# Kernel optimization log

Measured on AMD Instinct MI355X. Metric: run time of the kernel, lower is better.

## Reference

```python
"""Hybrid bidirectional encoder trunk: DEPTH layers, each a Conformer-style macaron layer with
sandwich RMSNorm around every sub-layer and a Hymba-style parallel-head-group token mixer.

Layer l:
  x = x + 1/2 * PostNorm(SwiGLU_1(PreNorm(x)))
  x = x +       PostNorm(Mix(PreNorm(x)))
  x = x + 1/2 * PostNorm(SwiGLU_2(PreNorm(x)))
Mix: one combined input projection -> [group A | group B]
  group A: global bidirectional GQA, per-head RMS-normalised q/k, 2-D axial rotary (row/col of a
           GRID_W-wide token grid), swept in 128-query blocks
  group B: windowed bidirectional GQA (|t-s| <= 128), ALiBi distance penalty, learned per-head sink
           logit, computed in banded 128-blocks
  per-group output RMSNorm, concat, one output projection.
The same parameters run two request batches:
  x_prompt (BATCH, SEQ, D_MODEL) -> y_prompt (BATCH, SEQ, D_MODEL)
  x_sample (DEC_BATCH, DEC_SEQ, D_MODEL) -> y_sample (DEC_BATCH, DEC_SEQ, D_MODEL)
Per-layer parameters are stacked along a leading DEPTH axis.
"""
import jax, jax.numpy as jnp
from jax import lax
import numpy as np

D_MODEL = 1024
BATCH = 2
SEQ = 16384
DEPTH = 2
DEC_BATCH = 2
DEC_SEQ = 8192

HEAD_DIM = 64
A_Q_HEADS = 8
A_KV_HEADS = 2
B_Q_HEADS = 8
B_KV_HEADS = 2
A_WIDTH = A_Q_HEADS * HEAD_DIM
B_WIDTH = B_Q_HEADS * HEAD_DIM
MIX_WIDTH = A_WIDTH + B_WIDTH
A_KV_WIDTH = A_KV_HEADS * HEAD_DIM
B_KV_WIDTH = B_KV_HEADS * HEAD_DIM
IN_WIDTH = A_WIDTH + 2 * A_KV_WIDTH + B_WIDTH + 2 * B_KV_WIDTH
D_FF = 2816
GRID_W = 64
ROPE_THETA = 10000.0
WINDOW = 128
Q_BLOCK = 128
NORM_EPS = 1e-6
FFN_RESID = 0.5
ATTN_SCALE = HEAD_DIM ** -0.5


def rms_norm(x, g):
    xf = x.astype(jnp.float32)
    y = xf * lax.rsqrt(jnp.mean(xf * xf, axis=-1, keepdims=True) + NORM_EPS)
    return (y * g.astype(jnp.float32)).astype(x.dtype)


def swiglu(x, w_gate, w_up, w_down):
    return (jax.nn.silu(x @ w_gate) * (x @ w_up)) @ w_down


def axial_rope_tables(seq_len):
    n_rows = seq_len // GRID_W
    row = jnp.repeat(jnp.arange(n_rows, dtype=jnp.float32), GRID_W)
    col = jnp.tile(jnp.arange(GRID_W, dtype=jnp.float32), n_rows)
    n_freq = HEAD_DIM // 4
    inv_freq = ROPE_THETA ** (-jnp.arange(n_freq, dtype=jnp.float32) / n_freq)
    ang = jnp.concatenate([row[:, None] * inv_freq[None, :], col[:, None] * inv_freq[None, :]], axis=-1)
    return jnp.cos(ang), jnp.sin(ang)


def apply_rope(x, cos, sin):
    b, s, h, d = x.shape
    xf = x.astype(jnp.float32).reshape(b, s, h, d // 2, 2)
    x0, x1 = xf[..., 0], xf[..., 1]
    c = cos[None, :, None, :]
    sn = sin[None, :, None, :]
    out = jnp.stack([x0 * c - x1 * sn, x0 * sn + x1 * c], axis=-1)
    return out.reshape(b, s, h, d).astype(x.dtype)


def alibi_slopes():
    return 2.0 ** (-8.0 * jnp.arange(1, B_Q_HEADS + 1, dtype=jnp.float32) / B_Q_HEADS)


def global_attention(q, k, v):
    b, s, hq, d = q.shape
    hkv = k.shape[2]
    g = hq // hkv
    nblk = s // Q_BLOCK
    qb = (q * ATTN_SCALE).reshape(b, nblk, Q_BLOCK, hkv, g, d).transpose(1, 0, 2, 3, 4, 5)

    def one_block(qi):
        sc = jnp.einsum('bqhgd,bshd->bhgqs', qi, k, preferred_element_type=jnp.float32)
        p = jax.nn.softmax(sc, axis=-1)
        return jnp.einsum('bhgqs,bshd->bqhgd', p.astype(v.dtype), v)

    o = lax.map(one_block, qb)
    return o.transpose(1, 0, 2, 3, 4, 5).reshape(b, s, hq * d)


def window_attention(q, k, v, sink, slopes):
    b, s, hq, d = q.shape
    hkv = k.shape[2]
    g = hq // hkv
    nblk = s // Q_BLOCK
    pad = ((0, 0), (WINDOW, WINDOW), (0, 0), (0, 0))
    kp = jnp.pad(k, pad).reshape(b, nblk + 2, Q_BLOCK, hkv, d)
    vp = jnp.pad(v, pad).reshape(b, nblk + 2, Q_BLOCK, hkv, d)
    kband = jnp.concatenate([kp[:, :-2], kp[:, 1:-1], kp[:, 2:]], axis=2)
    vband = jnp.concatenate([vp[:, :-2], vp[:, 1:-1], vp[:, 2:]], axis=2)
    qb = (q * ATTN_SCALE).reshape(b, nblk, Q_BLOCK, hkv, g, d)
    sc = jnp.einsum('bnqhgd,bnkhd->bnhgqk', qb, kband, preferred_element_type=jnp.float32)
    blk = jnp.arange(nblk)[:, None] * Q_BLOCK
    qpos = blk + jnp.arange(Q_BLOCK)[None, :]
    kpos = blk - WINDOW + jnp.arange(3 * Q_BLOCK)[None, :]
    dist = jnp.abs(qpos[:, :, None] - kpos[:, None, :])
    valid = (dist <= WINDOW) & (kpos >= 0)[:, None, :] & (kpos < s)[:, None, :]
    m_h = slopes.reshape(hkv, g)[None, None, :, :, None, None]
    sc = sc - m_h * dist.astype(jnp.float32)[None, :, None, None, :, :]
    sc = jnp.where(valid[None, :, None, None, :, :], sc, -jnp.inf)
    sink_l = sink.astype(jnp.float32).reshape(hkv, g)[None, None, :, :, None, None]
    mx = jnp.maximum(jnp.max(sc, axis=-1, keepdims=True), sink_l)
    e = jnp.exp(sc - mx)
    p = e / (jnp.sum(e, axis=-1, keepdims=True) + jnp.exp(sink_l - mx))
    o = jnp.einsum('bnhgqk,bnkhd->bnqhgd', p.astype(v.dtype), vband)
    return o.reshape(b, s, hq * d)


def token_mixer(h, w_in, a_q_norm, a_k_norm, b_sink, a_out_norm, b_out_norm, w_out, cos, sin, slopes):
    b, s, _ = h.shape
    proj = h @ w_in
    offs = np.cumsum([A_WIDTH, A_KV_WIDTH, A_KV_WIDTH, B_WIDTH, B_KV_WIDTH]).tolist()
    qa, ka, va, qb, kb, vb = jnp.split(proj, offs, axis=-1)
    qa = qa.reshape(b, s, A_Q_HEADS, HEAD_DIM)
    ka = ka.reshape(b, s, A_KV_HEADS, HEAD_DIM)
    va = va.reshape(b, s, A_KV_HEADS, HEAD_DIM)
    qa = apply_rope(rms_norm(qa, a_q_norm), cos, sin)
    ka = apply_rope(rms_norm(ka, a_k_norm), cos, sin)
    oa = global_attention(qa, ka, va)
    qb = qb.reshape(b, s, B_Q_HEADS, HEAD_DIM)
    kb = kb.reshape(b, s, B_KV_HEADS, HEAD_DIM)
    vb = vb.reshape(b, s, B_KV_HEADS, HEAD_DIM)
    ob = window_attention(qb, kb, vb, b_sink, slopes)
    merged = jnp.concatenate([rms_norm(oa, a_out_norm), rms_norm(ob, b_out_norm)], axis=-1)
    return merged @ w_out


def encoder_trunk(x, ffn1_pre, ffn1_post, ffn1_w_gate, ffn1_w_up, ffn1_w_down,
                  mix_pre, mix_post, w_in, a_q_norm, a_k_norm, b_sink, a_out_norm, b_out_norm, w_out,
                  ffn2_pre, ffn2_post, ffn2_w_gate, ffn2_w_up, ffn2_w_down):
    seq_len = x.shape[1]
    cos, sin = axial_rope_tables(seq_len)
    slopes = alibi_slopes()
    for l in range(DEPTH):
        h = swiglu(rms_norm(x, ffn1_pre[l]), ffn1_w_gate[l], ffn1_w_up[l], ffn1_w_down[l])
        x = x + FFN_RESID * rms_norm(h, ffn1_post[l])
        h = token_mixer(rms_norm(x, mix_pre[l]), w_in[l], a_q_norm[l], a_k_norm[l], b_sink[l],
                        a_out_norm[l], b_out_norm[l], w_out[l], cos, sin, slopes)
        x = x + rms_norm(h, mix_post[l])
        h = swiglu(rms_norm(x, ffn2_pre[l]), ffn2_w_gate[l], ffn2_w_up[l], ffn2_w_down[l])
        x = x + FFN_RESID * rms_norm(h, ffn2_post[l])
    return x


def setup_inputs(seed: int = 0) -> dict:
    key = jax.random.key(seed)
    ks = jax.random.split(key, 24)
    f32 = jnp.float32

    def nrm(k, shape, scale):
        return jax.random.normal(k, shape, f32) * scale

    def gain(k, n):
        return jnp.ones((DEPTH, n), f32) + 0.05 * jax.random.normal(k, (DEPTH, n), f32)

    return {
        "x_prompt": jax.random.normal(ks[0], (BATCH, SEQ, D_MODEL), f32),
        "x_sample": jax.random.normal(ks[1], (DEC_BATCH, DEC_SEQ, D_MODEL), f32),
        "ffn1_pre": gain(ks[2], D_MODEL),
        "ffn1_post": gain(ks[3], D_MODEL),
        "ffn1_w_gate": nrm(ks[4], (DEPTH, D_MODEL, D_FF), D_MODEL ** -0.5),
        "ffn1_w_up": nrm(ks[5], (DEPTH, D_MODEL, D_FF), D_MODEL ** -0.5),
        "ffn1_w_down": nrm(ks[6], (DEPTH, D_FF, D_MODEL), D_FF ** -0.5),
        "mix_pre": gain(ks[7], D_MODEL),
        "mix_post": gain(ks[8], D_MODEL),
        "w_in": nrm(ks[9], (DEPTH, D_MODEL, IN_WIDTH), D_MODEL ** -0.5),
        "a_q_norm": gain(ks[10], HEAD_DIM),
        "a_k_norm": gain(ks[11], HEAD_DIM),
        "b_sink": nrm(ks[12], (DEPTH, B_Q_HEADS), 0.5),
        "a_out_norm": gain(ks[13], A_WIDTH),
        "b_out_norm": gain(ks[14], B_WIDTH),
        "w_out": nrm(ks[15], (DEPTH, MIX_WIDTH, D_MODEL), MIX_WIDTH ** -0.5),
        "ffn2_pre": gain(ks[16], D_MODEL),
        "ffn2_post": gain(ks[17], D_MODEL),
        "ffn2_w_gate": nrm(ks[18], (DEPTH, D_MODEL, D_FF), D_MODEL ** -0.5),
        "ffn2_w_up": nrm(ks[19], (DEPTH, D_MODEL, D_FF), D_MODEL ** -0.5),
        "ffn2_w_down": nrm(ks[20], (DEPTH, D_FF, D_MODEL), D_FF ** -0.5),
    }


def reference(x_prompt, x_sample, ffn1_pre, ffn1_post, ffn1_w_gate, ffn1_w_up, ffn1_w_down,
              mix_pre, mix_post, w_in, a_q_norm, a_k_norm, b_sink, a_out_norm, b_out_norm, w_out,
              ffn2_pre, ffn2_post, ffn2_w_gate, ffn2_w_up, ffn2_w_down):
    y_prompt = encoder_trunk(x_prompt, ffn1_pre, ffn1_post, ffn1_w_gate, ffn1_w_up, ffn1_w_down,
                             mix_pre, mix_post, w_in, a_q_norm, a_k_norm, b_sink, a_out_norm, b_out_norm, w_out,
                             ffn2_pre, ffn2_post, ffn2_w_gate, ffn2_w_up, ffn2_w_down)
    y_sample = encoder_trunk(x_sample, ffn1_pre, ffn1_post, ffn1_w_gate, ffn1_w_up, ffn1_w_down,
                             mix_pre, mix_post, w_in, a_q_norm, a_k_norm, b_sink, a_out_norm, b_out_norm, w_out,
                             ffn2_pre, ffn2_post, ffn2_w_gate, ffn2_w_up, ffn2_w_down)
    return (y_prompt, y_sample)
```

## Files before the change

kernel.hip:

```cpp
#include <hip/hip_runtime.h>
#include <cstdio>
#include <cstdint>
#ifndef PG8_WGM
#define PG8_WGM 8
#endif
namespace pg8 {
#define PG8_LAS __attribute__((address_space(3)))
typedef unsigned short bf16_t;
typedef short bf16x8 __attribute__((ext_vector_type(8)));
typedef float f32x4 __attribute__((ext_vector_type(4)));
typedef unsigned u32x4 __attribute__((ext_vector_type(4)));
constexpr int BM = 256, BK = 64, HALF = 128, HTB = HALF * BK * 2  , STAGE_BYTES = 8 * HTB, NXCD = 8, WGM = PG8_WGM;

__host__ __device__ __forceinline__ int lds_byte(int r, int c) { const int st = (r >> 4) * 2 + (c >> 5), rr = r & 15, cc = c & 31, ob = rr * 64 + cc * 2; return st * 1024 + (ob ^ (((ob >> 9) & 1) << 5)); }
__host__ __device__ __forceinline__ void stage_rc(int b, int& R, int& C) { const int st = b / 1024, sb = b % 1024, swz = sb ^ (((sb >> 9) & 1) << 5); R = (st >> 1) * 16 + swz / 64; C = (st & 1) * 32 + (swz % 64) / 2; }
__host__ __device__ __forceinline__ int perm32(int rho) { const int n = rho >> 4, i = rho & 15; return 8 * (i >> 2) + 4 * n + (i & 3); }

struct Unit { int pm, pn; };
struct Gemm { const bf16_t* A; const bf16_t* Bt; int M, N, K; };

struct StaticOrder {
    int nM, nN, nwg, G, c, nfull, rev;
    __host__ __device__ void init(int M, int N, int G_, int c_, bool half_tail = false, bool rev_ = false) { nM = M / BM; nN = N / BM; nwg = nM * nN; G = G_; c = c_; nfull = nwg; rev = rev_ ? 1 : 0;
        if (half_tail) { const int f = (nwg / G) * G; if ((G & 1) == 0 && (nwg - f) * 2 == G) nfull = f; } }
// ... 292 lines not shown
                    for (int k = 0; k < 2; ++k) At[m][k] = *(const PG8_LAS bf16x8*)(lds + so + aoff + m * 2048 + k * 1024);
                PG8_WAIT_L(0);
                PG8_MMA(0, 0, At, B0); PG8_MMA(0, 1, At, B1);
                st = (st == 2) ? 0 : st + 1;
            }
            PG8_BAR;
#undef HS_STAGE
            E.half(acc, hu, hh, wr, wc, fr, fq);
        }
    }
#undef PG8_SA
#undef PG8_SB
#undef PG8_STAGE
#undef PG8_LDA
#undef PG8_LDB
#undef PG8_MMA
#undef PG8_WAIT_V
#undef PG8_WAIT_L
#undef PG8_BAR
#undef PG8_SCHED
}
}

#ifndef PG8_SP2
#define PG8_SP2 true
#endif
#ifndef PG8_ALIGN
#define PG8_ALIGN true
#endif
#include <hip/hip_bf16.h>
#include <cmath>
namespace attn_body {
using bf16=__hip_bfloat16;
using bf16x8=__attribute__((ext_vector_type(8)))short;
using s16x4=__attribute__((ext_vector_type(4)))short;
using f32x16=__attribute__((ext_vector_type(16)))float;
using u32x4=__attribute__((ext_vector_type(4)))unsigned;
constexpr int D=64,PITCH=1536,OPITCH=1024;
constexpr int NW=8,QBLK=32,QB=QBLK*NW,KVBLK=64;
__device__ __forceinline__ int crow(int r,int hi){return (r&3)+8*(r>>2)+4*hi;}
#define SBAR() __builtin_amdgcn_sched_barrier(0)
__device__ __forceinline__ void cmask(f32x16&p0,f32x16&p1,int jb,int qrel,int hi){
  const float NEG=-INFINITY; int kb=64*jb+4*hi;
  #pragma unroll
  for(int r=0;r<16;++r){int kv=kb+(r&3)+8*(r>>2); if(kv>qrel)p0[r]=NEG; if(kv+32>qrel)p1[r]=NEG;}
}

__device__ __forceinline__ void wmask(f32x16&p0,f32x16&p1,float fb,float slope2){
  const float NEG=-INFINITY;
  #pragma unroll
  for(int r=0;r<16;++r){ const float c=(float)((r&3)+8*(r>>2)); const float a0=__builtin_fabsf(fb-c), a1=__builtin_fabsf(fb-c-32.f);
    p0[r]=(a0<=128.f)?(p0[r]-slope2*a0):NEG; p1[r]=(a1<=128.f)?(p1[r]-slope2*a1):NEG; }
}
constexpr int NSLOT=3, SLOTB=8192;
constexpr int LDS_K=0, LDS_V=NSLOT*SLOTB, LDS_WS=2*NSLOT*SLOTB, LDS_OST=LDS_WS+NW*64*4, LDS_BYTES=LDS_OST+NW*4096;
constexpr float C2=0.125f*1.4426950408889634f;
__device__ __forceinline__ void glds16(const void*gsrc,unsigned lds_dst){unsigned keep;
  asm volatile("s_mov_b32 %0, m0\n\ts_mov_b32 m0, %2\n\ts_nop 0\n\tglobal_load_lds_dwordx4 %1, off\n\ts_mov_b32 m0, %0":"=&s"(keep):"v"(gsrc),"s"(lds_dst):"memory");}
__device__ __forceinline__ float max3f(float a,float b,float c){float r;asm("v_max3_f32 %0, %1, %2, %3":"=v"(r):"v"(a),"v"(b),"v"(c));return r;}
__device__ __forceinline__ float max2f(float a,float b){float r;asm("v_max_f32_e32 %0, %1, %2":"=v"(r):"v"(a),"v"(b));return r;}
__device__ __forceinline__ float fadd_s(float a,float b){float r;asm("v_add_f32_e32 %0, %1, %2":"=v"(r):"v"(a),"v"(b));return r;}
__device__ __forceinline__ float fsub_s(float a,float b){float r;asm("v_sub_f32_e32 %0, %1, %2":"=v"(r):"v"(a),"v"(b));return r;}
typedef float f32x2_t __attribute__((ext_vector_type(2))); typedef __bf16 bf16x2_t __attribute__((ext_vector_type(2)));
__device__ __forceinline__ unsigned cvtpk_s(float lo,float hi){f32x2_t v={lo,hi};bf16x2_t b=__builtin_convertvector(v,bf16x2_t);return __builtin_bit_cast(unsigned,b);}
#define WAIT_BAR(N) asm volatile("s_waitcnt vmcnt(" #N ") lgkmcnt(0)\n\ts_barrier":::"memory")

__device__ __forceinline__ void qkt(f32x16&p0,f32x16&p1,const char*Kslot,const bf16x8*qr,const f32x16&negm,int r32,int hi){
  const char*kb=Kslot+hi*1024+r32*16;
  #pragma unroll
  for(int d0=0;d0<4;++d0){
    const bf16x8 b0=*reinterpret_cast<const bf16x8*>(kb+d0*2048);
    const bf16x8 b1=*reinterpret_cast<const bf16x8*>(kb+d0*2048+512);
    if(d0==0){p0=__builtin_amdgcn_mfma_f32_32x32x16_bf16(b0,qr[0],negm,0,0,0);p1=__builtin_amdgcn_mfma_f32_32x32x16_bf16(b1,qr[0],negm,0,0,0);}
    else{p0=__builtin_amdgcn_mfma_f32_32x32x16_bf16(b0,qr[d0],p0,0,0,0);p1=__builtin_amdgcn_mfma_f32_32x32x16_bf16(b1,qr[d0],p1,0,0,0);}}
}
typedef __attribute__((address_space(3))) const char* lds_cptr;
typedef short v4i16_t __attribute__((ext_vector_type(4)));
__device__ __forceinline__ void kload8(bf16x8*kf,lds_cptr kp){
  kf[0]=*(const __attribute__((address_space(3))) bf16x8*)(kp);      kf[1]=*(const __attribute__((address_space(3))) bf16x8*)(kp+512);
  kf[2]=*(const __attribute__((address_space(3))) bf16x8*)(kp+2048); kf[3]=*(const __attribute__((address_space(3))) bf16x8*)(kp+2560);
  kf[4]=*(const __attribute__((address_space(3))) bf16x8*)(kp+4096); kf[5]=*(const __attribute__((address_space(3))) bf16x8*)(kp+4608);
  kf[6]=*(const __attribute__((address_space(3))) bf16x8*)(kp+6144); kf[7]=*(const __attribute__((address_space(3))) bf16x8*)(kp+6656);
}
__device__ __forceinline__ void kload2(bf16x8*kf,lds_cptr kp,int j){ kf[2*j]=*(const __attribute__((address_space(3))) bf16x8*)(kp+j*2048); kf[2*j+1]=*(const __attribute__((address_space(3))) bf16x8*)(kp+j*2048+512); }
__device__ __forceinline__ s16x4 vtr(lds_cptr p){ return __builtin_bit_cast(s16x4,__builtin_amdgcn_ds_read_tr16_b64_v4i16((__attribute__((address_space(3))) v4i16_t*)p)); }
__device__ __forceinline__ float rowmax(const f32x16&p0,const f32x16&p1){
  float a=max3f(p0[0],p0[1],p1[0]),b=max3f(p0[2],p0[3],p1[1]);a=max3f(a,p1[2],p1[3]);
  #pragma unroll
  for(int r=4;r<16;r+=4){a=max3f(a,p0[r],p0[r+1]);b=max3f(b,p0[r+2],p0[r+3]);a=max3f(a,p1[r],p1[r+1]);b=max3f(b,p1[r+2],p1[r+3]);}
  const float m=max2f(a,b);
  auto rr=__builtin_amdgcn_permlane32_swap(__float_as_uint(m),__float_as_uint(m),false,false);
  return max2f(__uint_as_float(rr[0]),__uint_as_float(rr[1]));
}
__device__ __forceinline__ void pv(f32x16*o,int vb,bf16x8 pa0,bf16x8 pa1,bf16x8 pa2,bf16x8 pa3){
  #pragma unroll
  for(int d0=0;d0<2;++d0){s16x4 lo[4],hi[4];
    #pragma unroll
    for(int ks=0;ks<4;++ks){
      asm volatile("ds_read_b64_tr_b16 %0,%1 offset:%c2":"=&v"(lo[ks]):"v"(vb),"i"(d0*4096+ks*1024):"memory");
      asm volatile("ds_read_b64_tr_b16 %0,%1 offset:%c2":"=&v"(hi[ks]):"v"(vb),"i"(d0*4096+ks*1024+512):"memory");}
    asm volatile("s_waitcnt lgkmcnt(0)":::"memory");SBAR();
    #define PK(k) (bf16x8){lo[k][0],lo[k][1],lo[k][2],lo[k][3],hi[k][0],hi[k][1],hi[k][2],hi[k][3]}
    o[d0]=__builtin_amdgcn_mfma_f32_32x32x16_bf16(pa0,PK(0),o[d0],0,0,0);
    o[d0]=__builtin_amdgcn_mfma_f32_32x32x16_bf16(pa1,PK(1),o[d0],0,0,0);
    o[d0]=__builtin_amdgcn_mfma_f32_32x32x16_bf16(pa2,PK(2),o[d0],0,0,0);
    o[d0]=__builtin_amdgcn_mfma_f32_32x32x16_bf16(pa3,PK(3),o[d0],0,0,0);
    #undef PK
  }
}
#ifndef ATTN_STORE16
#define ATTN_STORE16(p,v) (*(u32x4*)(p)=(v))
#endif
template<int MODE,int THRL,bool NOMAX> __device__ __forceinline__ void attn_unit(const bf16*Qs,const bf16*__restrict__ Ks,const bf16*__restrict__ Vs,bf16*Os,int S,int q0,float sink2,float slope2,float*ssq,char*shm,int tid_in){
  int tid_=tid_in; asm volatile("":"+v"(tid_)); const int tid=tid_,lane=tid&63,r32=lane&31,hi=lane>>5; const int wid=__builtin_amdgcn_readfirstlane(tid>>6);
  int kt0=0,kend=S/KVBLK;
  if(MODE==1){ kt0=(q0>=128?(q0-128):0)/KVBLK; const int ke=q0+QB+128; kend=(ke<S?ke:S)/KVBLK; }
  const bf16*Qw=Qs+(long)(q0+wid*QBLK)*PITCH;
  const bf16*Kh=Ks+(long)kt0*KVBLK*PITCH,*Vh=Vs+(long)kt0*KVBLK*PITCH;
  const unsigned lds0=(unsigned)(uintptr_t)shm;
  float*wsf=(float*)(shm+LDS_WS)+wid*64;
  const bf16*ksrc=Kh+(long)lane*PITCH+wid*8;
  const bf16*vsrc=Vh+(long)(16*(wid&3)+(lane>>2))*PITCH+(wid>>2)*32+(lane&3)*8;
  const unsigned kdst=lds0+LDS_K+wid*1024, vdst=lds0+LDS_V+wid*1024;
  #define DMA_K(t,slot) glds16(ksrc+(long)(t)*KVBLK*PITCH,(unsigned)__builtin_amdgcn_readfirstlane(kdst+(slot)))
  #define DMA_V(t,slot) glds16(vsrc+(long)(t)*KVBLK*PITCH,(unsigned)__builtin_amdgcn_readfirstlane(vdst+(slot)))
  const int vb0=(int)(lds0+LDS_V)+((lane>>4)&1)*32+(lane&3)*8+(4*hi+((lane&15)>>2))*64;
  const char*Kbase=shm+LDS_K; bf16x8 kf[8];
  const lds_cptr shm3=(lds_cptr)shm; const lds_cptr kp0=shm3+LDS_K+hi*1024+r32*16; const lds_cptr vp0=shm3+LDS_V+((lane>>4)&1)*32+(lane&3)*8+(4*hi+((lane&15)>>2))*64;
  const int NT=kend-kt0;
  DMA_K(0,0);DMA_V(0,0);DMA_K(1,SLOTB);
  bf16x8 qr[4];
  #pragma unroll
  for(int d0=0;d0<4;++d0)qr[d0]=*reinterpret_cast<const bf16x8*>(&Qw[(long)r32*PITCH+d0*16+hi*8]);
  float mhat=0.f,l_reg=0.f;f32x16 o[2];o[0]=f32x16{};o[1]=f32x16{};f32x16 negm=f32x16{};
  if(MODE==1){ mhat=sink2; l_reg=(hi==0)?1.f:0.f;
    #pragma unroll
    for(int r=0;r<16;++r)negm[r]=-sink2; }
  if(!NOMAX)asm volatile("":"+v"(negm));
  f32x16 lsum=f32x16{}; bf16x8 onesv;
  #pragma unroll
  for(int i_=0;i_<8;++i_)onesv[i_]=(short)0x3F80;
  asm volatile("":"+v"(onesv));
  const int qrel=wid*QBLK+r32;
  const int qk0=q0+qrel-kt0*KVBLK-4*hi;
  #define CMASK(P0,P1,t) do{ if(MODE==1) wmask(P0,P1,(float)(qk0-(t)*KVBLK),slope2); }while(0)
  bool resc=false;
  #define START(P0,P1) do{ resc=false; if(!NOMAX){ const float rm=rowmax(P0,P1); \
    if(MODE==0 || __any(rm>(float)THRL)) { const float dl=(MODE==0)?rm:__builtin_fmaxf(rm,0.f); mhat=fadd_s(mhat,dl); if(MODE==1) l_reg*=__builtin_amdgcn_exp2f(-dl); \
      _Pragma("unroll") for(int r=0;r<16;++r){P0[r]=fsub_s(P0[r],dl);P1[r]=fsub_s(P1[r],dl);} \
      _Pragma("unroll") for(int r=0;r<16;++r)negm[r]=-mhat; asm volatile("":"+v"(negm)); } } \
    _Pragma("unroll") for(int r=0;r<16;++r)P0[r]=__builtin_amdgcn_exp2f(P0[r]); }while(0)
  #define RESC() do{ if(resc){ asm volatile("s_waitcnt lgkmcnt(0)":::"memory"); \
      _Pragma("unroll") for(int d_=0;d_<2;++d_) _Pragma("unroll") for(int r=0;r<16;++r)o[d_][r]*=wsf[crow(r,hi)]; } }while(0)
  f32x16 pA0,pA1,pB0,pB1;
  int sl_prev=0,sl_cur=0,sl_next=SLOTB;
  #define ROT() do{sl_prev=sl_cur;sl_cur=sl_next;sl_next=(sl_next==(NSLOT-1)*SLOTB)?0:sl_next+SLOTB;}while(0)
  DMA_K(2,2*SLOTB);
  WAIT_BAR(3);
  qkt(pA0,pA1,Kbase,qr,(NOMAX?f32x16{}:negm),r32,hi);asm volatile("s_nop 15\n\ts_nop 7":"+v"(pA0),"+v"(pA1));CMASK(pA0,pA1,0);
  START(pA0,pA1);
  _Pragma("unroll") for(int r=0;r<16;++r)pA1[r]=__builtin_amdgcn_exp2f(pA1[r]);
  WAIT_BAR(0);
  DMA_K(3,0);DMA_V(1,SLOTB);
  ROT();
  kload8(kf,kp0+sl_cur);
  WAIT_BAR(2);
  s16x4 vlo[8],vhi[8]; u32x4 pw0,pw1,pw2,pw3;
  #define PKW(P,B) cvtpk_s(P[B],P[B+1])
  #define PAF(k) __builtin_bit_cast(bf16x8,pw##k)
  #define VFR(i) (bf16x8){vlo[i][0],vlo[i][1],vlo[i][2],vlo[i][3],vhi[i][0],vhi[i][1],vhi[i][2],vhi[i][3]}
  #define PIN(x) asm volatile("":"+v"(x))
  #define MX3(a,b,c) __builtin_fmaxf(__builtin_fmaxf((a),(b)),(c))
  #define GAPA(MF,A0,A1,A2,A3,W0,W1,PW) do{ MF; if(!NOMAX){ sacc+=A0; sacc+=A1; sacc+=A2; sacc+=A3; PIN(sacc); } W0; W1; PIN(PW); SBAR(); }while(0)
  #define LSUM(k) do{ if(NOMAX){ lsum=__builtin_amdgcn_mfma_f32_32x32x16_bf16(PAF(k),onesv,lsum,0,0,0); SBAR(); } }while(0)
  #define NEGM (NOMAX?f32x16{}:negm)
  #define EX(v) __builtin_amdgcn_exp2f(v)
  #define GAPB(MF,X,B) do{ MF; X[B]=EX(X[B]); X[B+1]=EX(X[B+1]); X[B+2]=EX(X[B+2]); X[B+3]=EX(X[B+3]); PIN(X); SBAR(); }while(0)
  #define VRD(i) do{ vlo[i]=vtr(vp_+(((i)>>2)*4096+((i)&3)*1024)); vhi[i]=vtr(vp_+(((i)>>2)*4096+((i)&3)*1024+512)); }while(0)
  #define KRD(G,j) do{ if(G){ kload2(kf,kp0+sl_next,j); SBAR(); } }while(0)
  #define STEP(C0,C1,P0,P1,t,GK,GV,GL) do{ SBAR(); \
    const lds_cptr vp_=vp0+sl_prev; \
    VRD(0); SBAR(); float sacc=(P0[0]+P0[1]); \
    GAPA(C0=__builtin_amdgcn_mfma_f32_32x32x16_bf16(kf[0],qr[0],NEGM,0,0,0), P0[2],P0[3],P0[4],P0[5],     pw0[0]=PKW(P0,0), pw0[1]=PKW(P0,2), pw0); \
    VRD(4); SBAR(); GAPA(C1=__builtin_amdgcn_mfma_f32_32x32x16_bf16(kf[1],qr[0],NEGM,0,0,0), P0[6],P0[7],P0[8],P0[9],     pw0[2]=PKW(P0,4), pw0[3]=PKW(P0,6), pw0); \
    VRD(1); SBAR(); GAPA(C0=__builtin_amdgcn_mfma_f32_32x32x16_bf16(kf[2],qr[1],C0,0,0,0),   P0[10],P0[11],P0[12],P0[13], pw1[0]=PKW(P0,8), pw1[1]=PKW(P0,10), pw1); \
    VRD(5); SBAR(); GAPA(C1=__builtin_amdgcn_mfma_f32_32x32x16_bf16(kf[3],qr[1],C1,0,0,0),   P0[14],P0[15],P1[0],P1[1],   pw1[2]=PKW(P0,12),pw1[3]=PKW(P0,14), pw1); \
    VRD(2); SBAR(); GAPA(C0=__builtin_amdgcn_mfma_f32_32x32x16_bf16(kf[4],qr[2],C0,0,0,0),   P1[2],P1[3],P1[4],P1[5],     pw2[0]=PKW(P1,0), pw2[1]=PKW(P1,2), pw2); \
    VRD(6); SBAR(); GAPA(C1=__builtin_amdgcn_mfma_f32_32x32x16_bf16(kf[5],qr[2],C1,0,0,0),   P1[6],P1[7],P1[8],P1[9],     pw2[2]=PKW(P1,4), pw2[3]=PKW(P1,6), pw2); \
    VRD(3); SBAR(); GAPA(C0=__builtin_amdgcn_mfma_f32_32x32x16_bf16(kf[6],qr[3],C0,0,0,0),   P1[10],P1[11],P1[12],P1[13], pw3[0]=PKW(P1,8), pw3[1]=PKW(P1,10), pw3); \
    VRD(7); SBAR(); GAPA(C1=__builtin_amdgcn_mfma_f32_32x32x16_bf16(kf[7],qr[3],C1,0,0,0),   P1[14],P1[15],0.f,0.f,       pw3[2]=PKW(P1,12),pw3[3]=PKW(P1,14), pw3); \
    if(!NOMAX)l_reg+=sacc; \
    if(GK){DMA_K((t)+3,sl_cur);} if(GV){DMA_V((t)+1,sl_next);} \
    CMASK(C0,C1,t); \
    if(!NOMAX){ float a=MX3(C0[0],C0[1],C1[0]),b=MX3(C0[2],C0[3],C1[1]); a=MX3(a,C1[2],C1[3]); \
      _Pragma("unroll") for(int r=4;r<16;r+=4){a=MX3(a,C0[r],C0[r+1]);b=MX3(b,C0[r+2],C0[r+3]);a=MX3(a,C1[r],C1[r+1]);b=MX3(b,C1[r+2],C1[r+3]);} \
      float rm=__builtin_fmaxf(a,b); { auto rr=__builtin_amdgcn_permlane32_swap(__float_as_uint(rm),__float_as_uint(rm),false,false); rm=__builtin_fmaxf(__uint_as_float(rr[0]),__uint_as_float(rr[1])); } \
      resc=false; \
      if(__builtin_expect(__any(rm>(float)THRL),0)){ const float dl=__builtin_fmaxf(rm,0.f); mhat+=dl; \
        _Pragma("unroll") for(int r=0;r<16;++r){C0[r]-=dl;C1[r]-=dl;} \
        _Pragma("unroll") for(int r=0;r<16;++r)negm[r]=-mhat; asm volatile("":"+v"(negm)); \
        const float f=__builtin_amdgcn_exp2f(-dl); l_reg*=f; if(hi==0)wsf[r32]=f; resc=true; } } \
    SBAR(); \
    GAPB(o[0]=__builtin_amdgcn_mfma_f32_32x32x16_bf16(PAF(0),VFR(0),o[0],0,0,0), C0,0); \
    GAPB(o[1]=__builtin_amdgcn_mfma_f32_32x32x16_bf16(PAF(0),VFR(4),o[1],0,0,0), C0,4); LSUM(0); \
    KRD(GL,0); GAPB(o[0]=__builtin_amdgcn_mfma_f32_32x32x16_bf16(PAF(1),VFR(1),o[0],0,0,0), C0,8); \
    KRD(GL,1); GAPB(o[1]=__builtin_amdgcn_mfma_f32_32x32x16_bf16(PAF(1),VFR(5),o[1],0,0,0), C0,12); LSUM(1); \
    KRD(GL,2); GAPB(o[0]=__builtin_amdgcn_mfma_f32_32x32x16_bf16(PAF(2),VFR(2),o[0],0,0,0), C1,0); \
    KRD(GL,3); GAPB(o[1]=__builtin_amdgcn_mfma_f32_32x32x16_bf16(PAF(2),VFR(6),o[1],0,0,0), C1,4); LSUM(2); \
    GAPB(o[0]=__builtin_amdgcn_mfma_f32_32x32x16_bf16(PAF(3),VFR(3),o[0],0,0,0), C1,8); \
    GAPB(o[1]=__builtin_amdgcn_mfma_f32_32x32x16_bf16(PAF(3),VFR(7),o[1],0,0,0), C1,12); LSUM(3); \
    }while(0)
  int t=1;
  for(;t+5<NT;t+=2){
    STEP(pB0,pB1,pA0,pA1,t,true,true,true);     WAIT_BAR(2); RESC(); ROT();
    STEP(pA0,pA1,pB0,pB1,t+1,true,true,true);   WAIT_BAR(2); RESC(); ROT();
  }
  #define ENDW(tt) do{ if((tt)+3<NT){WAIT_BAR(2);} else if((tt)+2<NT){WAIT_BAR(1);} else {WAIT_BAR(0);} }while(0)
  for(;t+1<NT;t+=2){
    STEP(pB0,pB1,pA0,pA1,t,(t+3<NT),(t+1<NT),(t+1<NT));       ENDW(t);   RESC(); ROT();
    STEP(pA0,pA1,pB0,pB1,t+1,(t+4<NT),(t+2<NT),(t+2<NT));     ENDW(t+1); RESC(); ROT();
  }
  STEP(pB0,pB1,pA0,pA1,NT-1,false,false,false); RESC();
  { float sacc=pB0[0]+pB0[1]; _Pragma("unroll") for(int r=2;r<16;++r)sacc+=pB0[r]; _Pragma("unroll") for(int r=0;r<16;++r)sacc+=pB1[r]; l_reg+=sacc;
    pw0=(u32x4){PKW(pB0,0),PKW(pB0,2),PKW(pB0,4),PKW(pB0,6)};pw1=(u32x4){PKW(pB0,8),PKW(pB0,10),PKW(pB0,12),PKW(pB0,14)};pw2=(u32x4){PKW(pB1,0),PKW(pB1,2),PKW(pB1,4),PKW(pB1,6)};pw3=(u32x4){PKW(pB1,8),PKW(pB1,10),PKW(pB1,12),PKW(pB1,14)};
    SBAR(); pv(o,vb0+sl_cur,PAF(0),PAF(1),PAF(2),PAF(3)); LSUM(0); LSUM(1); LSUM(2); LSUM(3); }
  #undef PKW
  #undef PAF
  #undef VFR
  #undef PIN
  #undef MX3
  #undef GAPA
  #undef LSUM
  #undef GAPB
  #undef EX
  #undef VRD
  #undef KRD
  #undef STEP
  #undef ENDW
  {auto rr=__builtin_amdgcn_permlane32_swap(__float_as_uint(l_reg),__float_as_uint(l_reg),false,false);l_reg=__uint_as_float(rr[0])+__uint_as_float(rr[1]);}
  if(hi==0)wsf[32+r32]=l_reg;asm volatile("s_waitcnt lgkmcnt(0)":::"memory");
  float rli[16];
  #pragma unroll
  for(int r=0;r<16;++r)rli[r]=NOMAX?__builtin_amdgcn_rcpf(lsum[r]):__builtin_amdgcn_rcpf(wsf[32+crow(r,hi)]);
  #undef NEGM
  bf16*Ow=Os+(long)(q0+wid*QBLK)*OPITCH;
  { bf16*stg=(bf16*)(shm+LDS_OST)+wid*2048;
    #pragma unroll
    for(int r=0;r<16;++r){const int orow=crow(r,hi);
      #pragma unroll
      for(int d0=0;d0<2;++d0)stg[orow*64+d0*32+r32]=__float2bfloat16(o[d0][r]*rli[r]);}
    asm volatile("s_waitcnt lgkmcnt(0)":::"memory");
    #pragma unroll
    for(int i=0;i<4;++i){const int row=i*8+(lane>>3),ch=lane&7; const u32x4 v=*(const u32x4*)(stg+row*64+ch*8); ATTN_STORE16(Ow+(long)row*OPITCH+ch*8,v);
      float sq=0.f;
      #pragma unroll
      for(int k=0;k<4;++k){const float a=__uint_as_float(v[k]<<16),b=__uint_as_float(v[k]&0xffff0000u); sq+=a*a+b*b;}
      sq+=__shfl_xor(sq,1); sq+=__shfl_xor(sq,2); sq+=__shfl_xor(sq,4);
      if(ch==0)ssq[(long)(q0+wid*QBLK+row)*16]=sq;} }
  asm volatile("s_waitcnt lgkmcnt(0)\n\ts_barrier":::"memory");
  #undef DMA_K
  #undef DMA_V
  #undef CMASK
  #undef START
  #undef RESC
  #undef ROT
}
constexpr int ATTN_LDS_BYTES=LDS_BYTES;
#undef SBAR
#undef WAIT_BAR
}
#include <hip/hip_cooperative_groups.h>
namespace cg = cooperative_groups;
constexpr int NWAVES = 8;
// ... 253 lines not shown
    bool nomax;
    { int ln_ = tid_in & 63; float a = __builtin_fabsf(gq[ln_]), b = __builtin_fabsf(gk[ln_]);
#pragma unroll
      for (int o = 1; o < 64; o <<= 1) { a = __builtin_fmaxf(a, __shfl_xor(a, o)); b = __builtin_fmaxf(b, __shfl_xor(b, o)); }
      const float B2 = 64.f * a * b * attn_body::C2; nomax = __builtin_amdgcn_readfirstlane((int)(B2 < 96.f)) != 0; }
    for (int L = vcu; L < 3072; L += G) {
        int mode, S, rowbase, q0, hq;
        if (L < 1536) {
            mode = 0; int b, hkv, g, qb;
            if (L < 1024) { const int i = L >> 8, v = L & 255, x = v >> 5, c = v & 31, u = 128 * (x & 1) + i * 32 + c, combo = x >> 1; b = combo >> 1; hkv = combo & 1; g = u >> 6; qb = u & 63; S = S_P; rowbase = b * S_P; }
            else { const int Ls = L - 1024, i = Ls >> 8, v = Ls & 255, x = v >> 5, c = v & 31, u = 64 * (x & 1) + i * 32 + c, combo = x >> 1; b = combo >> 1; hkv = combo & 1; g = u >> 5; qb = u & 31; S = S_S; rowbase = M_P + b * S_S; }
            hq = hkv * 4 + g; q0 = qb * 256;
        } else {
            mode = 1; const int Lw = L - 1536; hq = Lw & 7; const int row0 = (Lw >> 3) * 256;
            if (row0 < M_P) { S = S_P; rowbase = row0 & ~(S_P - 1); } else { S = S_S; rowbase = M_P + ((row0 - M_P) & ~(S_S - 1)); }
            q0 = row0 - rowbase;
        }
        const attn_body::bf16* Q = P + (size_t)rowbase * NIN + mode * 768 + hq * 64;
        const attn_body::bf16* K = P + (size_t)rowbase * NIN + mode * 768 + 512 + (hq >> 2) * 64;
        const attn_body::bf16* V = K + 128;
        attn_body::bf16* Oo = O + (size_t)rowbase * DM + mode * 512 + hq * 64; float* sq = ssq + (size_t)rowbase * 16 + mode * 8 + hq;
        if (mode == 0) { if (nomax) attn_body::attn_unit<0, 8, true>(Q, K, V, Oo, S, q0, 0.f, 0.f, sq, lds, tid_in); else attn_body::attn_unit<0, 8, false>(Q, K, V, Oo, S, q0, 0.f, 0.f, sq, lds, tid_in); }
        else { const float sink2 = sink[hq] * LOG2E; const float slope2 = __builtin_amdgcn_exp2f(-(float)(hq + 1)) * LOG2E; attn_body::attn_unit<1, 8, false>(Q, K, V, Oo, S, q0, sink2, slope2, sq, lds, tid_in); }
    }
}

struct Args { const float* in[21]; float* out; unsigned char* ws; };
__global__ void __launch_bounds__(NWAVES * 64, 2) mega_fwd(Args args) {
    extern __shared__ __attribute__((aligned(16))) unsigned char lds[];
    cg::grid_group grid = cg::this_grid();
    const int wave = __builtin_amdgcn_readfirstlane((int)threadIdx.x >> 6);
#define lane ({ int l_ = (int)__builtin_amdgcn_mbcnt_hi(~0u, __builtin_amdgcn_mbcnt_lo(~0u, 0u)); asm volatile("" : "+v"(l_)); l_; })
#define MYTID() ((wave << 6) | lane)
    const int G = gridDim.x; const int bx = blockIdx.x; const int vcu = (G % 8 == 0) ? (bx % 8) * (G / 8) + bx / 8 : bx;
    const int gw = vcu * NWAVES + wave, NGW = G * NWAVES;
    typedef const __attribute__((address_space(4))) Args* kargp_t;
    kargp_t kap = (kargp_t)__builtin_amdgcn_kernarg_segment_ptr();
#define KARG() ({ kargp_t p_ = kap; asm volatile("" : "+s"(p_)); p_; })
#define INP(i) (KARG()->in[i])
#define ws (KARG()->ws)
#define xout (KARG()->out)
#define XB ((bfu*)(ws + WS_ACT))
#define HB ((bfu*)(ws + WS_BIG))
#define PB ((bfu*)(ws + WS_BIG))
#define OB ((bfu*)(ws + WS_O))
#define RSX ((float*)(ws + WS_RSX))
#define SSQ ((float*)(ws + WS_SSQ))
#define YB ((bfu*)xout)
    LAS unsigned char* ldsp = (LAS unsigned char*)lds;
    if (MYTID() < 32) ((LAS unsigned*)(ldsp + MISC_OFF))[MYTID()] = 0u;
    __syncthreads();
    XcdBarrier xbar = xcd_barrier_post((unsigned*)(ws + WS_CTL), (volatile LAS unsigned*)(ldsp + MISC_OFF) + 8, MYTID() == 0);

    PH(0) for (int rp = 0; rp < REP_PRO; ++rp) {
        constexpr int I_G = (DM / 64) * (DFF / 32), I_D = (DFF / 64) * (DM / 32), I_I = (DM / 64) * (NIN / 32), I_O = (DM / 64) * (DM / 32);
        constexpr int PER_LAYER = 4 * I_G + 2 * I_D + I_I + I_O, NITEMS = DEPTH * PER_LAYER;
#define TI_DECODE(d, it_) do { const int l_ = (it_) / PER_LAYER; int r = (it_) % PER_LAYER; unsigned char* wl_ = ws + (size_t)l_ * W_LAYER; \
            if (r < I_G) { d = TiDesc{INP(4) + (size_t)l_ * DM * DFF, (bfu*)(wl_ + W_GU1), INP(2) + l_ * DM, nullptr, DM, DFF, 1, r}; break; } r -= I_G; \
            if (r < I_G) { d = TiDesc{INP(5) + (size_t)l_ * DM * DFF, (bfu*)(wl_ + W_GU1), INP(2) + l_ * DM, nullptr, DM, DFF, 2, r}; break; } r -= I_G; \
            if (r < I_D) { d = TiDesc{INP(6) + (size_t)l_ * DM * DFF, (bfu*)(wl_ + W_D1), nullptr, nullptr, DFF, DM, 0, r}; break; } r -= I_D; \
            if (r < I_I) { d = TiDesc{INP(9) + (size_t)l_ * DM * NIN, (bfu*)(wl_ + W_IN), INP(7) + l_ * DM, nullptr, DM, NIN, 3, r}; break; } r -= I_I; \
            if (r < I_O) { d = TiDesc{INP(15) + (size_t)l_ * DM * DM, (bfu*)(wl_ + W_OUT), INP(13) + l_ * 512, INP(14) + l_ * 512, DM, DM, 0, r}; break; } r -= I_O; \
            if (r < I_G) { d = TiDesc{INP(18) + (size_t)l_ * DM * DFF, (bfu*)(wl_ + W_GU2), INP(16) + l_ * DM, nullptr, DM, DFF, 1, r}; break; } r -= I_G; \
            if (r < I_G) { d = TiDesc{INP(19) + (size_t)l_ * DM * DFF, (bfu*)(wl_ + W_GU2), INP(16) + l_ * DM, nullptr, DM, DFF, 2, r}; break; } r -= I_G; \
            d = TiDesc{INP(20) + (size_t)l_ * DM * DFF, (bfu*)(wl_ + W_D2), nullptr, nullptr, DFF, DM, 0, r}; } while (0)
        const int ln = lane;
        for (int it = gw; it < NITEMS; it += 2 * NGW) {
            TiDesc da, db; f32x4 va[8], vb[8], ga[2], gb[2]; size_t dsta, dstb = 0; const bool two = (it + NGW) < NITEMS;
            TI_DECODE(da, it); ti_load(da, ln, va, ga, dsta);
            if (two) { TI_DECODE(db, it + NGW); ti_load(db, ln, vb, gb, dstb); }
            ti_store(da, va, ga, dsta);
            if (two) ti_store(db, vb, gb, dstb);
        }
#undef TI_DECODE
        for (int m = 4 * lsg(gw); m < M; m += 4 * lsg(NGW)) { const float* xr = (m < M_P) ? INP(0) + (size_t)m * DM : INP(1) + (size_t)(m - M_P) * DM; e_first_rows4(xr, XB + (size_t)m * DM, RSX + m, lane); }
    }
    grid.sync();

#define GEMM_SWIGLU(WOFF) do { pg8::Gemm g{XB, (const bfu*)(wl + (WOFF)), M, 2 * DFF, DM}; pg8::StaticOrder S; S.init(M, 2 * DFF, lsg(G), lsg(bx), HALF_TAIL_GU); pg8::EpiSwiGLU E{HB, DFF, RSX}; \
        pg8::gemm_phase<pg8::EpiSwiGLU, pg8::StaticOrder, SWIGLU_ALIGN, GEMM_SP2>(ldsp, g, S, E, MYTID()); } while (0)
#ifndef DOWN_REV
#define DOWN_REV true
#endif
#define GEMM_PLAIN(A_, WOFF, N_, K_, O_, LDC) do { pg8::Gemm g{(A_), (const bfu*)(wl + (WOFF)), M, (N_), (K_)}; pg8::StaticOrder S; S.init(M, (N_), lsg(G), lsg(bx), false, DOWN_REV); pg8::EpiPlain E{(O_), (LDC), 0, 0, 1.0f}; \
        pg8::gemm_phase<pg8::EpiPlain, pg8::StaticOrder, true, GEMM_SP2>(ldsp, g, S, E, MYTID()); } while (0)
#define GEMM_WIN() do { pg8::Gemm g{XB, (const bfu*)(wl + W_IN), M, NIN, DM}; pg8::StaticOrder S; S.init(M, NIN, lsg(G), lsg(bx)); pg8::EpiWin E{PB, RSX, INP(10) + l * 64, INP(11) + l * 64, attn_body::C2}; \
        pg8::gemm_phase<pg8::EpiWin, pg8::StaticOrder, true, GEMM_SP2>(ldsp, g, S, E, MYTID()); } while (0)
#define GEMM_WOUT() do { pg8::Gemm g{OB, (const bfu*)(wl + W_OUT), M, DM, DM}; pg8::StaticOrder S; S.init(M, DM, lsg(G), lsg(bx)); pg8::EpiOutNorm E{YB, YLD, SSQ}; \
        pg8::gemm_phase<pg8::EpiOutNorm, pg8::StaticOrder, true, GEMM_SP2>(ldsp, g, S, E, MYTID()); } while (0)
#ifndef EP_ROWS
#define EP_ROWS 4
#endif
#define E_POST(GP, SCALE, FINAL) do { for (int rp = 0; rp < ((FINAL) ? 1 : REP_EPOST); ++rp) for (int m = EP_ROWS * lsg(gw); m < M; m += EP_ROWS * lsg(NGW)) \
        e_post_rows<FINAL, EP_ROWS>(YB + (size_t)m * YLD, XB + (size_t)m * DM, RSX + m, xout + (size_t)m * DM, (GP), rp == 0 ? (SCALE) : 0.0f, lane); } while (0)

#pragma nounroll
    for (int l = 0; l < DEPTH; ++l) {
#define wl (ws + (size_t)l * W_LAYER)
        PH(1) for (int rp = 0; rp < REP_GU; ++rp) GEMM_SWIGLU(W_GU1);
        GSYNC();
        PH(2) for (int rp = 0; rp < REP_DN; ++rp) GEMM_PLAIN(HB, W_D1, DM, DFF, YB, YLD);
        GSYNC();
        PH(3) E_POST(INP(3) + l * DM, 0.5f, false);
        GSYNC();
        PH(4) for (int rp = 0; rp < REP_GEMM; ++rp) GEMM_WIN();
        GSYNC();
        PH(6) for (int rp = 0; rp < REP_ATTN; ++rp) attn_phase((char*)lds, (const attn_body::bf16*)PB, (attn_body::bf16*)OB, INP(12) + l * 8, SSQ, INP(10) + l * 64, INP(11) + l * 64, lsg(vcu), lsg(G), MYTID());
        GSYNC();
        PH(8) for (int rp = 0; rp < REP_GEMM; ++rp) GEMM_WOUT();
        GSYNC();
        PH(9) E_POST(INP(8) + l * DM, 1.0f, false);
        GSYNC();
        PH(10) for (int rp = 0; rp < REP_GU; ++rp) GEMM_SWIGLU(W_GU2);
        GSYNC();
        PH(11) for (int rp = 0; rp < REP_DN; ++rp) GEMM_PLAIN(HB, W_D2, DM, DFF, YB, YLD);
        GSYNC();
        if (l + 1 < DEPTH) { PH(12) E_POST(INP(17) + l * DM, 0.5f, false); GSYNC(); }
        else { PH(12) E_POST(INP(17) + l * DM, 0.5f, true); }
    }
}

#undef ws
#undef xout
#undef XB
#undef HB
#undef PB
#undef OB
#undef RSX
#undef SSQ
#undef YB
#undef wl
#undef lane
#undef MYTID
extern "C" void kernel_launch(void* const* d_in, const int* in_sizes, int n_in, void* d_out, int out_size, void* d_ws, size_t ws_size, hipStream_t stream) {
    static int grid = 0;
    if (grid == 0) {
        if (n_in != 21 || out_size != M * DM || ws_size < WS_END) { fprintf(stderr, "kernel_launch: unexpected shapes (n_in %d out %d ws %zu)\n", n_in, out_size, ws_size); grid = -1; return; }
        int dev = 0, cus = 0, per_cu = 0;
        hipGetDevice(&dev); hipDeviceGetAttribute(&cus, hipDeviceAttributeMultiprocessorCount, dev);
        hipFuncSetAttribute((const void*)mega_fwd, hipFuncAttributeMaxDynamicSharedMemorySize, LDS_BYTES);
        if (hipOccupancyMaxActiveBlocksPerMultiprocessor(&per_cu, (const void*)mega_fwd, NWAVES * 64, LDS_BYTES) != hipSuccess || per_cu < 1) per_cu = 1;
        (void)hipGetLastError();
        grid = cus * per_cu;
    }
    if (grid < 0) return;
    if (hipMemsetAsync((char*)d_ws + WS_CTL, 0, CTL_BYTES, stream) != hipSuccess) { fprintf(stderr, "kernel_launch: memset of the barrier words failed\n"); return; }
    Args a{};
    for (int i = 0; i < 21; ++i) a.in[i] = (const float*)d_in[i];
    a.out = (float*)d_out; a.ws = (unsigned char*)d_ws;
    void* kargs[] = {&a};
    hipError_t e = hipLaunchCooperativeKernel((const void*)mega_fwd, dim3(grid), dim3(NWAVES * 64), kargs, LDS_BYTES, stream);
    if (e != hipSuccess) fprintf(stderr, "cooperative launch failed: %s (grid %d)\n", hipGetErrorString(e), grid);
}
```

Baseline: 7.068 ms.

## Deepen attention K/V LDS ring to five slots and drop per-step barrier

The attention inner loop's K/V staging ring grows from three to five LDS slots. K is prefetched four tiles ahead and V two ahead, and one wait+barrier per unrolled pair of steps is removed, so more global-to-LDS latency is hidden behind MFMA work. This raises LDS use, which may reduce occupancy, and makes slot reuse and barrier placement harder to get right. A TAIL_CONV option is also added to spread weight conversion into the tails of later GEMM phases, but it is off by default.

```diff
diff --git a/kernel.hip b/kernel.hip
--- a/kernel.hip
+++ b/kernel.hip
@@ -368,7 +368,7 @@
   for(int r=0;r<16;++r){ const float c=(float)((r&3)+8*(r>>2)); const float a0=__builtin_fabsf(fb-c), a1=__builtin_fabsf(fb-c-32.f);
     p0[r]=(a0<=128.f)?(p0[r]-slope2*a0):NEG; p1[r]=(a1<=128.f)?(p1[r]-slope2*a1):NEG; }
 }
-constexpr int NSLOT=3, SLOTB=8192;
+constexpr int NSLOT=5, SLOTB=8192;
 constexpr int LDS_K=0, LDS_V=NSLOT*SLOTB, LDS_WS=2*NSLOT*SLOTB, LDS_OST=LDS_WS+NW*64*4, LDS_BYTES=LDS_OST+NW*4096;
 constexpr float C2=0.125f*1.4426950408889634f;
 __device__ __forceinline__ void glds16(const void*gsrc,unsigned lds_dst){unsigned keep;
@@ -469,18 +469,17 @@
   #define RESC() do{ if(resc){ asm volatile("s_waitcnt lgkmcnt(0)":::"memory"); \
       _Pragma("unroll") for(int d_=0;d_<2;++d_) _Pragma("unroll") for(int r=0;r<16;++r)o[d_][r]*=wsf[crow(r,hi)]; } }while(0)
   f32x16 pA0,pA1,pB0,pB1;
-  int sl_prev=0,sl_cur=0,sl_next=SLOTB;
-  #define ROT() do{sl_prev=sl_cur;sl_cur=sl_next;sl_next=(sl_next==(NSLOT-1)*SLOTB)?0:sl_next+SLOTB;}while(0)
-  DMA_K(2,2*SLOTB);
-  WAIT_BAR(3);
+  int sl_prev=0,sl_cur=0,sl_next=SLOTB,sl_n2=2*SLOTB;
+  #define ROT() do{sl_prev=sl_cur;sl_cur=sl_next;sl_next=sl_n2;sl_n2=(sl_n2==(NSLOT-1)*SLOTB)?0:sl_n2+SLOTB;}while(0)
+  DMA_K(2,2*SLOTB);DMA_K(3,3*SLOTB);DMA_V(1,SLOTB);
+  WAIT_BAR(5);
   qkt(pA0,pA1,Kbase,qr,(NOMAX?f32x16{}:negm),r32,hi);asm volatile("s_nop 15\n\ts_nop 7":"+v"(pA0),"+v"(pA1));CMASK(pA0,pA1,0);
   START(pA0,pA1);
   _Pragma("unroll") for(int r=0;r<16;++r)pA1[r]=__builtin_amdgcn_exp2f(pA1[r]);
-  WAIT_BAR(0);
-  DMA_K(3,0);DMA_V(1,SLOTB);
+  WAIT_BAR(2);
+  DMA_K(4,4*SLOTB);DMA_V(2,2*SLOTB);
   ROT();
   kload8(kf,kp0+sl_cur);
-  WAIT_BAR(2);
   s16x4 vlo[8],vhi[8]; u32x4 pw0,pw1,pw2,pw3;
   #define PKW(P,B) cvtpk_s(P[B],P[B+1])
   #define PAF(k) __builtin_bit_cast(bf16x8,pw##k)
@@ -506,7 +505,7 @@
     VRD(3); SBAR(); GAPA(C0=__builtin_amdgcn_mfma_f32_32x32x16_bf16(kf[6],qr[3],C0,0,0,0),   P1[10],P1[11],P1[12],P1[13], pw3[0]=PKW(P1,8), pw3[1]=PKW(P1,10), pw3); \
     VRD(7); SBAR(); GAPA(C1=__builtin_amdgcn_mfma_f32_32x32x16_bf16(kf[7],qr[3],C1,0,0,0),   P1[14],P1[15],0.f,0.f,       pw3[2]=PKW(P1,12),pw3[3]=PKW(P1,14), pw3); \
     if(!NOMAX)l_reg+=sacc; \
-    if(GK){DMA_K((t)+3,sl_cur);} if(GV){DMA_V((t)+1,sl_next);} \
+    if(GK){DMA_K((t)+4,sl_prev);} if(GV){DMA_V((t)+2,sl_n2);} \
     CMASK(C0,C1,t); \
     if(!NOMAX){ float a=MX3(C0[0],C0[1],C1[0]),b=MX3(C0[2],C0[3],C1[1]); a=MX3(a,C1[2],C1[3]); \
       _Pragma("unroll") for(int r=4;r<16;r+=4){a=MX3(a,C0[r],C0[r+1]);b=MX3(b,C0[r+2],C0[r+3]);a=MX3(a,C1[r],C1[r+1]);b=MX3(b,C1[r+2],C1[r+3]);} \
@@ -529,12 +528,12 @@
   int t=1;
   for(;t+5<NT;t+=2){
     STEP(pB0,pB1,pA0,pA1,t,true,true,true);     WAIT_BAR(2); RESC(); ROT();
-    STEP(pA0,pA1,pB0,pB1,t+1,true,true,true);   WAIT_BAR(2); RESC(); ROT();
+    STEP(pA0,pA1,pB0,pB1,t+1,true,true,true);   RESC(); ROT();
   }
-  #define ENDW(tt) do{ if((tt)+3<NT){WAIT_BAR(2);} else if((tt)+2<NT){WAIT_BAR(1);} else {WAIT_BAR(0);} }while(0)
+  #define ENDW(tt) do{ if((tt)+4<NT){WAIT_BAR(2);} else if((tt)+2<NT){WAIT_BAR(1);} else {WAIT_BAR(0);} }while(0)
   for(;t+1<NT;t+=2){
-    STEP(pB0,pB1,pA0,pA1,t,(t+3<NT),(t+1<NT),(t+1<NT));       ENDW(t);   RESC(); ROT();
-    STEP(pA0,pA1,pB0,pB1,t+1,(t+4<NT),(t+2<NT),(t+2<NT));     ENDW(t+1); RESC(); ROT();
+    STEP(pB0,pB1,pA0,pA1,t,(t+4<NT),(t+2<NT),(t+1<NT));       ENDW(t);   RESC(); ROT();
+    STEP(pA0,pA1,pB0,pB1,t+1,(t+5<NT),(t+3<NT),(t+2<NT));     if(t+3>=NT){WAIT_BAR(0);} RESC(); ROT();
   }
   STEP(pB0,pB1,pA0,pA1,NT-1,false,false,false); RESC();
   { float sacc=pB0[0]+pB0[1]; _Pragma("unroll") for(int r=2;r<16;++r)sacc+=pB0[r]; _Pragma("unroll") for(int r=0;r<16;++r)sacc+=pB1[r]; l_reg+=sacc;
@@ -894,9 +893,8 @@
     __syncthreads();
     XcdBarrier xbar = xcd_barrier_post((unsigned*)(ws + WS_CTL), (volatile LAS unsigned*)(ldsp + MISC_OFF) + 8, MYTID() == 0);
 
-    PH(0) for (int rp = 0; rp < REP_PRO; ++rp) {
-        constexpr int I_G = (DM / 64) * (DFF / 32), I_D = (DFF / 64) * (DM / 32), I_I = (DM / 64) * (NIN / 32), I_O = (DM / 64) * (DM / 32);
-        constexpr int PER_LAYER = 4 * I_G + 2 * I_D + I_I + I_O, NITEMS = DEPTH * PER_LAYER;
+    constexpr int I_G = (DM / 64) * (DFF / 32), I_D = (DFF / 64) * (DM / 32), I_I = (DM / 64) * (NIN / 32), I_O = (DM / 64) * (DM / 32);
+    constexpr int PER_LAYER = 4 * I_G + 2 * I_D + I_I + I_O;
 #define TI_DECODE(d, it_) do { const int l_ = (it_) / PER_LAYER; int r = (it_) % PER_LAYER; unsigned char* wl_ = ws + (size_t)l_ * W_LAYER; \
             if (r < I_G) { d = TiDesc{INP(4) + (size_t)l_ * DM * DFF, (bfu*)(wl_ + W_GU1), INP(2) + l_ * DM, nullptr, DM, DFF, 1, r}; break; } r -= I_G; \
             if (r < I_G) { d = TiDesc{INP(5) + (size_t)l_ * DM * DFF, (bfu*)(wl_ + W_GU1), INP(2) + l_ * DM, nullptr, DM, DFF, 2, r}; break; } r -= I_G; \
@@ -906,15 +904,20 @@
             if (r < I_G) { d = TiDesc{INP(18) + (size_t)l_ * DM * DFF, (bfu*)(wl_ + W_GU2), INP(16) + l_ * DM, nullptr, DM, DFF, 1, r}; break; } r -= I_G; \
             if (r < I_G) { d = TiDesc{INP(19) + (size_t)l_ * DM * DFF, (bfu*)(wl_ + W_GU2), INP(16) + l_ * DM, nullptr, DM, DFF, 2, r}; break; } r -= I_G; \
             d = TiDesc{INP(20) + (size_t)l_ * DM * DFF, (bfu*)(wl_ + W_D2), nullptr, nullptr, DFF, DM, 0, r}; } while (0)
-        const int ln = lane;
-        for (int it = gw; it < NITEMS; it += 2 * NGW) {
-            TiDesc da, db; f32x4 va[8], vb[8], ga[2], gb[2]; size_t dsta, dstb = 0; const bool two = (it + NGW) < NITEMS;
-            TI_DECODE(da, it); ti_load(da, ln, va, ga, dsta);
-            if (two) { TI_DECODE(db, it + NGW); ti_load(db, ln, vb, gb, dstb); }
-            ti_store(da, va, ga, dsta);
-            if (two) ti_store(db, vb, gb, dstb);
-        }
-#undef TI_DECODE
+#define CONV_RANGE(LO, HI, W0, NW) do { const int ln_ = lane; const int nw_ = (NW); for (int it = (LO) + (W0); it < (HI); it += 2 * nw_) { \
+            TiDesc da, db; f32x4 va[8], vb[8], ga[2], gb[2]; size_t dsta, dstb = 0; const bool two = (it + nw_) < (HI); \
+            TI_DECODE(da, it); ti_load(da, ln_, va, ga, dsta); \
+            if (two) { TI_DECODE(db, it + nw_); ti_load(db, ln_, vb, gb, dstb); } \
+            ti_store(da, va, ga, dsta); \
+            if (two) ti_store(db, vb, gb, dstb); } } while (0)
+#ifndef TAIL_CONV
+#define TAIL_CONV 0
+#endif
+#define CONV_TAIL(LO, HI, NWG) do { const int G_ = lsg(G), rem_ = (NWG) % G_, bx_ = lsg(bx); const int lo_ = lsg(LO), hi_ = lsg(HI); \
+            int w0_ = lsg(gw), nw_t = lsg(NGW); if (rem_ != 0) { w0_ = (bx_ - rem_) * NWAVES + wave; nw_t = (G_ - rem_) * NWAVES; } \
+            if (rem_ == 0 || bx_ >= rem_) { asm volatile("" ::: "memory"); CONV_RANGE(lo_, hi_, lsg(w0_), lsg(nw_t)); asm volatile("" ::: "memory"); } } while (0)
+    PH(0) for (int rp = 0; rp < REP_PRO; ++rp) {
+        CONV_RANGE(0, TAIL_CONV ? 2 * I_G : DEPTH * PER_LAYER, lsg(gw), lsg(NGW));
         for (int m = 4 * lsg(gw); m < M; m += 4 * lsg(NGW)) { const float* xr = (m < M_P) ? INP(0) + (size_t)m * DM : INP(1) + (size_t)(m - M_P) * DM; e_first_rows4(xr, XB + (size_t)m * DM, RSX + m, lane); }
     }
     grid.sync();
@@ -940,12 +943,14 @@
     for (int l = 0; l < DEPTH; ++l) {
 #define wl (ws + (size_t)l * W_LAYER)
         PH(1) for (int rp = 0; rp < REP_GU; ++rp) GEMM_SWIGLU(W_GU1);
+        if (TAIL_CONV && l == 0) CONV_TAIL(2 * I_G, PER_LAYER, (M / 256) * (2 * DFF / 256));
         GSYNC();
-        PH(2) for (int rp = 0; rp < REP_DN; ++rp) GEMM_PLAIN(HB, W_D1, DM, DFF, YB, YLD);
+        PH(2) { GEMM_PLAIN(HB, W_D1, DM, DFF, YB, YLD); if (REP_DN == 2) GEMM_PLAIN(HB, W_D1, DM, DFF, YB, YLD); }
         GSYNC();
         PH(3) E_POST(INP(3) + l * DM, 0.5f, false);
         GSYNC();
         PH(4) for (int rp = 0; rp < REP_GEMM; ++rp) GEMM_WIN();
+        if (TAIL_CONV && l + 1 < DEPTH) CONV_TAIL((l + 1) * PER_LAYER, (l + 1) * PER_LAYER + 2 * I_G, (M / 256) * (NIN / 256));
         GSYNC();
         PH(6) for (int rp = 0; rp < REP_ATTN; ++rp) attn_phase((char*)lds, (const attn_body::bf16*)PB, (attn_body::bf16*)OB, INP(12) + l * 8, SSQ, INP(10) + l * 64, INP(11) + l * 64, lsg(vcu), lsg(G), MYTID());
         GSYNC();
@@ -954,8 +959,9 @@
         PH(9) E_POST(INP(8) + l * DM, 1.0f, false);
         GSYNC();
         PH(10) for (int rp = 0; rp < REP_GU; ++rp) GEMM_SWIGLU(W_GU2);
+        if (TAIL_CONV && l + 1 < DEPTH) CONV_TAIL((l + 1) * PER_LAYER + 2 * I_G, (l + 2) * PER_LAYER, (M / 256) * (2 * DFF / 256));
         GSYNC();
-        PH(11) for (int rp = 0; rp < REP_DN; ++rp) GEMM_PLAIN(HB, W_D2, DM, DFF, YB, YLD);
+        PH(11) { GEMM_PLAIN(HB, W_D2, DM, DFF, YB, YLD); if (REP_DN == 2) GEMM_PLAIN(HB, W_D2, DM, DFF, YB, YLD); }
         GSYNC();
         if (l + 1 < DEPTH) { PH(12) E_POST(INP(17) + l * DM, 0.5f, false); GSYNC(); }
         else { PH(12) E_POST(INP(17) + l * DM, 0.5f, true); }
@@ -974,6 +980,9 @@
 #undef wl
 #undef lane
 #undef MYTID
+#undef TI_DECODE
+#undef CONV_RANGE
+#undef CONV_TAIL
 extern "C" void kernel_launch(void* const* d_in, const int* in_sizes, int n_in, void* d_out, int out_size, void* d_ws, size_t ws_size, hipStream_t stream) {
     static int grid = 0;
     if (grid == 0) {
```

Result: no change. 7.043 ms (-0.3%).
